# Kernel tuning notes

Measured on AMD Instinct MI355X. Metric: run time of the kernel, lower is better.

The kernel has to match this reference:

```python
"""Hybrid YOCO-style decoder trunk: forgetting-attention (FoX) layers, then multi-head latent attention (MLA) layers that all read ONE shared compressed K/V.

Each layer (post-norm, DeepNorm residual scaling):
  x <- LN(alpha*x + 0.5*SwiGLU_1(x))        first macaron half-step FFN
  x <- LN(alpha*x + Mixer(x))                FoX (first DEPTH//2 layers) or MLA (rest)
  x <- LN(alpha*x + 0.5*SwiGLU_2(x))        second macaron half-step FFN
  x <- LN(alpha*x + sigmoid(x Wg + bg) * (p[i] Wp))   per-layer input embedding
The MLA latent c_kv, decoupled rotary key k_rope and up-projected K_nope / V are computed
once from the residual stream leaving the last FoX layer and reused by every MLA layer.

Inputs:  x (BATCH, SEQ, D_MODEL) float32, p (DEPTH, BATCH, SEQ, PLE_DIM) float32, weights.
Output:  (BATCH, SEQ, D_MODEL).
"""
import jax, jax.numpy as jnp
from jax import lax

D_MODEL = 1024
BATCH = 8
SEQ = 4096
DEPTH = 2

N_A = DEPTH // 2
N_B = DEPTH - N_A
PLE_DIM = 256
FOX_HEADS = 16
FOX_HEAD_DIM = D_MODEL // FOX_HEADS
FOX_IN = 3 * D_MODEL + FOX_HEADS
FOX_GATE_BIAS = 3.0
MLA_HEADS = 16
QK_NOPE_DIM = 128
QK_ROPE_DIM = 64
V_HEAD_DIM = 128
Q_LORA_RANK = 384
KV_LORA_RANK = 256
ROPE_THETA = 10000.0
D_FF = 2816
BLOCK_Q = 128
LN_EPS = 1e-5
RMS_EPS = 1e-6
ALPHA = (2 * DEPTH) ** 0.25
BETA = (8 * DEPTH) ** -0.25


def layer_norm(x, g, b):
    xf = x.astype(jnp.float32)
    mu = jnp.mean(xf, axis=-1, keepdims=True)
    xc = xf - mu
    var = jnp.mean(xc * xc, axis=-1, keepdims=True)
    y = xc * lax.rsqrt(var + LN_EPS) * g.astype(jnp.float32) + b.astype(jnp.float32)
    return y.astype(x.dtype)


def rms_norm(x, g):
    xf = x.astype(jnp.float32)
    y = xf * lax.rsqrt(jnp.mean(xf * xf, axis=-1, keepdims=True) + RMS_EPS) * g.astype(jnp.float32)
    return y.astype(x.dtype)


def post_norm(x, delta, g, b):
    return layer_norm(ALPHA * x + delta, g, b)


def swiglu(x, w_in, w_out):
    h = x @ w_in
    gate, up = h[..., :D_FF], h[..., D_FF:]
    return (jax.nn.silu(gate) * up) @ w_out


def rope_tables(seq_len):
    half = QK_ROPE_DIM // 2
    inv = ROPE_THETA ** (-jnp.arange(half, dtype=jnp.float32) * (2.0 / QK_ROPE_DIM))
    ang = jnp.arange(seq_len, dtype=jnp.float32)[:, None] * inv[None, :]
    return jnp.cos(ang), jnp.sin(ang)


def rope(x, cos, sin):
    half = x.shape[-1] // 2
    xf = x.astype(jnp.float32)
    x1, x2 = xf[..., :half], xf[..., half:]
    return jnp.concatenate([x1 * cos - x2 * sin, x2 * cos + x1 * sin], axis=-1).astype(x.dtype)


def causal_block_attention(score_fn, v):
    '''Causal softmax attention swept over 128-query blocks.
    score_fn(start) -> float32 logits [B,H,BLOCK_Q,S] for queries start..start+BLOCK_Q-1.
    v: [B,S,H,Dv]. Returns [B,S,H,Dv].'''
    B, S, H, Dv = v.shape
    n_blocks = S // BLOCK_Q
    k_pos = jnp.arange(S)

    def one_block(blk):
        start = blk * BLOCK_Q
        s = score_fn(start)
        q_pos = start + jnp.arange(BLOCK_Q)
        s = jnp.where(k_pos[None, :] <= q_pos[:, None], s, -jnp.inf)
        w = jax.nn.softmax(s, axis=-1).astype(v.dtype)
        return jnp.einsum('bhqk,bkhd->bqhd', w, v)

    o = lax.map(one_block, jnp.arange(n_blocks))
    return jnp.moveaxis(o, 0, 1).reshape(B, S, H, Dv)


def fox_mixer(x, w_in, b_f, w_o):
    '''Forgetting attention: logit[t,s] = q_t.k_s/sqrt(d) + sum_{s<j<=t} log f_j, no positional encoding.'''
    B, S, _ = x.shape
    h = x @ w_in
    q = h[..., :D_MODEL].reshape(B, S, FOX_HEADS, FOX_HEAD_DIM)
    k = h[..., D_MODEL:2 * D_MODEL].reshape(B, S, FOX_HEADS, FOX_HEAD_DIM)
    v = h[..., 2 * D_MODEL:3 * D_MODEL].reshape(B, S, FOX_HEADS, FOX_HEAD_DIM)
    f_logit = h[..., 3 * D_MODEL:].astype(jnp.float32) + b_f.astype(jnp.float32)
    cum = jnp.cumsum(jax.nn.log_sigmoid(f_logit), axis=1).transpose(0, 2, 1)
    scale = FOX_HEAD_DIM ** -0.5

    def scores(start):
        qb = lax.dynamic_slice_in_dim(q, start, BLOCK_Q, axis=1)
        cb = lax.dynamic_slice_in_dim(cum, start, BLOCK_Q, axis=2)
        s = jnp.einsum('bqhd,bkhd->bhqk', qb, k).astype(jnp.float32) * scale
        return s + cb[:, :, :, None] - cum[:, :, None, :]

    o = causal_block_attention(scores, v)
    return o.reshape(B, S, D_MODEL) @ w_o


def shared_kv(x, w_down, kv_norm, w_up, cos, sin):
    '''MLA key/value side, computed once from the stream after the last FoX layer.'''
    B, S, _ = x.shape
    h = x @ w_down
    c_kv = rms_norm(h[..., :KV_LORA_RANK], kv_norm)
    k_rope = rope(h[..., KV_LORA_RANK:], cos, sin)
    kv = jnp.einsum('bsc,chd->bshd', c_kv, w_up)
    return kv[..., :QK_NOPE_DIM], k_rope, kv[..., QK_NOPE_DIM:]


def mla_mixer(x, w_dq, q_norm, w_uq, w_o, k_nope, k_rope, v, cos, sin):
    B, S, _ = x.shape
    c_q = rms_norm(x @ w_dq, q_norm)
    q = jnp.einsum('bsc,chd->bshd', c_q, w_uq)
    q_nope = q[..., :QK_NOPE_DIM]
    q_rope = rope(q[..., QK_NOPE_DIM:], cos[:, None, :], sin[:, None, :])
    scale = (QK_NOPE_DIM + QK_ROPE_DIM) ** -0.5

    def scores(start):
        qn = lax.dynamic_slice_in_dim(q_nope, start, BLOCK_Q, axis=1)
        qr = lax.dynamic_slice_in_dim(q_rope, start, BLOCK_Q, axis=1)
        s = jnp.einsum('bqhd,bkhd->bhqk', qn, k_nope) + jnp.einsum('bqhr,bkr->bhqk', qr, k_rope)
        return s.astype(jnp.float32) * scale

    o = causal_block_attention(scores, v)
    return o.reshape(B, S, MLA_HEADS * V_HEAD_DIM) @ w_o


def setup_inputs(seed: int = 0) -> dict:
    key = jax.random.key(seed)
    ks = iter(jax.random.split(key, 32))
    f32 = jnp.float32

    def nrm(shape, fan_in, scale=1.0):
        return jax.random.normal(next(ks), shape, f32) * (scale * fan_in ** -0.5)

    def gain(shape):
        return 1.0 + 0.02 * jax.random.normal(next(ks), shape, f32)

    def small(shape, s=0.02):
        return s * jax.random.normal(next(ks), shape, f32)

    x = jax.random.normal(next(ks), (BATCH, SEQ, D_MODEL), f32)
    p = jax.random.normal(next(ks), (DEPTH, BATCH, SEQ, PLE_DIM), f32)
    ffn1_w_in = nrm((DEPTH, D_MODEL, 2 * D_FF), D_MODEL)
    ffn1_w_out = nrm((DEPTH, D_FF, D_MODEL), D_FF, BETA)
    ffn2_w_in = nrm((DEPTH, D_MODEL, 2 * D_FF), D_MODEL)
    ffn2_w_out = nrm((DEPTH, D_FF, D_MODEL), D_FF, BETA)
    ln_g = gain((DEPTH, 4, D_MODEL))
    ln_b = small((DEPTH, 4, D_MODEL))
    ple_w_gate = nrm((DEPTH, D_MODEL, D_MODEL), D_MODEL)
    ple_b_gate = small((DEPTH, D_MODEL))
    ple_w_proj = nrm((DEPTH, PLE_DIM, D_MODEL), PLE_DIM, BETA)
    fox_w_in = nrm((N_A, D_MODEL, FOX_IN), D_MODEL)
    fox_w_in = fox_w_in.at[:, :, 2 * D_MODEL:3 * D_MODEL].multiply(BETA)
    fox_b_f = FOX_GATE_BIAS + 0.5 * jax.random.normal(next(ks), (N_A, FOX_HEADS), f32)
    fox_w_o = nrm((N_A, D_MODEL, D_MODEL), D_MODEL, BETA)
    mla_w_dq = nrm((N_B, D_MODEL, Q_LORA_RANK), D_MODEL)
    mla_q_norm = gain((N_B, Q_LORA_RANK))
    mla_w_uq = nrm((N_B, Q_LORA_RANK, MLA_HEADS, QK_NOPE_DIM + QK_ROPE_DIM), Q_LORA_RANK)
    mla_w_o = nrm((N_B, MLA_HEADS * V_HEAD_DIM, D_MODEL), MLA_HEADS * V_HEAD_DIM, BETA)
    kv_w_down = nrm((D_MODEL, KV_LORA_RANK + QK_ROPE_DIM), D_MODEL)
    kv_norm = gain((KV_LORA_RANK,))
    kv_w_up = nrm((KV_LORA_RANK, MLA_HEADS, QK_NOPE_DIM + V_HEAD_DIM), KV_LORA_RANK)
    kv_w_up = kv_w_up.at[:, :, QK_NOPE_DIM:].multiply(BETA)
    return {'x': x, 'p': p,
            'ffn1_w_in': ffn1_w_in, 'ffn1_w_out': ffn1_w_out,
            'ffn2_w_in': ffn2_w_in, 'ffn2_w_out': ffn2_w_out,
            'ln_g': ln_g, 'ln_b': ln_b,
            'ple_w_gate': ple_w_gate, 'ple_b_gate': ple_b_gate, 'ple_w_proj': ple_w_proj,
            'fox_w_in': fox_w_in, 'fox_b_f': fox_b_f, 'fox_w_o': fox_w_o,
            'mla_w_dq': mla_w_dq, 'mla_q_norm': mla_q_norm, 'mla_w_uq': mla_w_uq, 'mla_w_o': mla_w_o,
            'kv_w_down': kv_w_down, 'kv_norm': kv_norm, 'kv_w_up': kv_w_up}


def reference(x, p, ffn1_w_in, ffn1_w_out, ffn2_w_in, ffn2_w_out, ln_g, ln_b,
              ple_w_gate, ple_b_gate, ple_w_proj, fox_w_in, fox_b_f, fox_w_o,
              mla_w_dq, mla_q_norm, mla_w_uq, mla_w_o, kv_w_down, kv_norm, kv_w_up):
    S = x.shape[1]
    cos, sin = rope_tables(S)
    k_nope = k_rope = v_shared = None
    for i in range(DEPTH):
        if i == N_A:
            k_nope, k_rope, v_shared = shared_kv(x, kv_w_down, kv_norm, kv_w_up, cos, sin)
        x = post_norm(x, 0.5 * swiglu(x, ffn1_w_in[i], ffn1_w_out[i]), ln_g[i, 0], ln_b[i, 0])
        if i < N_A:
            mix = fox_mixer(x, fox_w_in[i], fox_b_f[i], fox_w_o[i])
        else:
            j = i - N_A
            mix = mla_mixer(x, mla_w_dq[j], mla_q_norm[j], mla_w_uq[j], mla_w_o[j],
                            k_nope, k_rope, v_shared, cos, sin)
        x = post_norm(x, mix, ln_g[i, 1], ln_b[i, 1])
        x = post_norm(x, 0.5 * swiglu(x, ffn2_w_in[i], ffn2_w_out[i]), ln_g[i, 2], ln_b[i, 2])
        gate = jax.nn.sigmoid((x @ ple_w_gate[i] + ple_b_gate[i]).astype(jnp.float32)).astype(x.dtype)
        x = post_norm(x, gate * (p[i] @ ple_w_proj[i]), ln_g[i, 3], ln_b[i, 3])
    return x
```

## Files before the change

### kernel.hip

```cpp
#include <hip/hip_runtime.h>
#include <hip/hip_cooperative_groups.h>
#include <cstdio>
#include <cstdint>
#include <cmath>
namespace cg = cooperative_groups;
#ifndef MULTI_LAUNCH
#define MULTI_LAUNCH 0
#endif
namespace pg8 {
#define PG8_LAS __attribute__((address_space(3)))
typedef unsigned short bf16_t;
typedef short bf16x8 __attribute__((ext_vector_type(8)));
typedef float f32x4 __attribute__((ext_vector_type(4)));
typedef unsigned u32x4 __attribute__((ext_vector_type(4)));
constexpr int BM = 256, BK = 64, HALF = 128, HTB = HALF * BK * 2  , STAGE_BYTES = 8 * HTB, NXCD = 8, WGM = 8;

__host__ __device__ __forceinline__ int lds_byte(int r, int c) { const int st = (r >> 4) * 2 + (c >> 5), rr = r & 15, cc = c & 31, ob = rr * 64 + cc * 2; return st * 1024 + (ob ^ (((ob >> 9) & 1) << 5)); }
__host__ __device__ __forceinline__ void stage_rc(int b, int& R, int& C) { const int st = b / 1024, sb = b % 1024, swz = sb ^ (((sb >> 9) & 1) << 5); R = (st >> 1) * 16 + swz / 64; C = (st & 1) * 32 + (swz % 64) / 2; }
__host__ __device__ __forceinline__ int perm32(int rho) { const int n = rho >> 4, i = rho & 15; return 8 * (i >> 2) + 4 * n + (i & 3); }

struct Unit { int pm, pn; };
struct Gemm { const bf16_t* A; const bf16_t* Bt; int M, N, K; };

struct StaticOrder {
// ... 312 lines not shown
typedef float f32x2_t __attribute__((ext_vector_type(2))); typedef __bf16 bf16x2_t __attribute__((ext_vector_type(2)));
__device__ __forceinline__ unsigned cvtpk(float lo, float hi) { f32x2_t v = {lo, hi}; bf16x2_t b = __builtin_convertvector(v, bf16x2_t); return __builtin_bit_cast(unsigned, b); }
__device__ __forceinline__ s16x4 vtr(const ALAS unsigned char* p) { return __builtin_bit_cast(s16x4, __builtin_amdgcn_ds_read_tr16_b64_v4i16((ALAS s16x4*)p)); }

template <int DQK, int DN, int DV, bool BIAS>
__device__ __forceinline__ void attn_unit(ALAS unsigned char* lds, const unsigned char* wsb, unsigned qoff, int qp, unsigned knoff, int knp, unsigned kroff, int krp,
                                          unsigned voff, int vp, unsigned ooff, int op, const float* nb, int q0) {
    constexpr int KP = DQK * 2 + 16, KBUF = 64 * KP, VBUF = 64 * DV * 2, OFF_V = 2 * KBUF, OFF_B = OFF_V + 2 * VBUF;
    constexpr int NKN = DN / 64, NKR = (DQK - DN) / 64, NVC = DV / 64, NST = DQK / 16, NDB = DV / 32;
    int tid_ = threadIdx.x; asm volatile("" : "+v"(tid_));
    const int tid = tid_, lane = tid & 63, r32 = lane & 31, hi = lane >> 5; const int wid = __builtin_amdgcn_readfirstlane(tid >> 6);
    const int NT = (q0 + 256) / 64;
    const int qrow = q0 + 32 * wid + r32, qmin = q0 + 32 * wid, qmax = qmin + 31;
    const int skey = tid >> 3, sc = tid & 7;
    const unsigned lkn = (unsigned)(skey * knp * 2 + sc * 16), lkr = (unsigned)(skey * krp * 2 + sc * 16), lv = (unsigned)(skey * vp * 2 + sc * 16);
    const unsigned tkn = 64u * (unsigned)knp * 2u, tkr = 64u * (unsigned)krp * 2u, tv = 64u * (unsigned)vp * 2u;
    u32x4 kreg[NKN + NKR], vreg[NVC]; f32x4 breg = (f32x4){0.f, 0.f, 0.f, 0.f};
#define ATT_LOADK(t) do { \
    _Pragma("unroll") for (int i_ = 0; i_ < NKN; ++i_) kreg[i_] = *(const u32x4*)(wsb + (size_t)(knoff + (unsigned)(t) * tkn + lkn) + i_ * 128); \
    _Pragma("unroll") for (int i_ = 0; i_ < NKR; ++i_) kreg[NKN + i_] = *(const u32x4*)(wsb + (size_t)(kroff + (unsigned)(t) * tkr + lkr) + i_ * 128); \
    if (BIAS) { if (tid < 16) breg = *(const f32x4*)(nb + 64 * (t) + 4 * tid); } } while (0)
#define ATT_LOADV(t) do { \
    _Pragma("unroll") for (int i_ = 0; i_ < NVC; ++i_) vreg[i_] = *(const u32x4*)(wsb + (size_t)(voff + (unsigned)(t) * tv + lv) + i_ * 128); } while (0)
#define ATT_STORE(buf) do { \
    _Pragma("unroll") for (int i_ = 0; i_ < NKN + NKR; ++i_) *(ALAS u32x4*)(lds + (buf) * KBUF + skey * KP + sc * 16 + i_ * 128) = kreg[i_]; \
    _Pragma("unroll") for (int i_ = 0; i_ < NVC; ++i_) *(ALAS u32x4*)(lds + OFF_V + (buf) * VBUF + (2 * i_ + (sc >> 2)) * 4096 + skey * 64 + (sc & 3) * 16) = vreg[i_]; \
    if (BIAS) { if (tid < 16) *(ALAS f32x4*)(lds + OFF_B + (buf) * 256 + tid * 16) = breg; } } while (0)
    ATT_LOADK(0); ATT_LOADV(0);
    bf16x8 qr[NST];
#pragma unroll
    for (int st = 0; st < NST; ++st) qr[st] = *(const bf16x8*)(wsb + (size_t)(qoff + (unsigned)(qrow * qp * 2 + 16 * hi)) + 32 * st);
    f32x16 o[NDB];
#pragma unroll
    for (int db = 0; db < NDB; ++db)
#pragma unroll
        for (int r = 0; r < 16; ++r) o[db][r] = 0.f;
    float mrun = -INFINITY, lrun = 0.f;
    ATT_STORE(0);
    __syncthreads();
    for (int t = 0; t < NT; ++t) {
        const int buf = t & 1;
        if (t + 1 < NT) ATT_LOADK(t + 1);
        if (64 * t <= qmax) {
            const ALAS unsigned char* kb = lds + buf * KBUF + r32 * KP + hi * 16;
            f32x16 p0, p1;
#pragma unroll
            for (int r = 0; r < 16; ++r) { p0[r] = 0.f; p1[r] = 0.f; }
#pragma unroll
            for (int st = 0; st < NST; ++st) {
                const bf16x8 k0 = *(const ALAS bf16x8*)(kb + st * 32), k1 = *(const ALAS bf16x8*)(kb + 32 * KP + st * 32);
                p0 = __builtin_amdgcn_mfma_f32_32x32x16_bf16(k0, qr[st], p0, 0, 0, 0);
                p1 = __builtin_amdgcn_mfma_f32_32x32x16_bf16(k1, qr[st], p1, 0, 0, 0);
            }
            if (BIAS) {
                const ALAS float* bb = (const ALAS float*)(lds + OFF_B + buf * 256);
#pragma unroll
                for (int g = 0; g < 4; ++g) { const f32x4 b0 = *(const ALAS f32x4*)(bb + 8 * g + 4 * hi), b1 = *(const ALAS f32x4*)(bb + 32 + 8 * g + 4 * hi);
#pragma unroll
                    for (int e = 0; e < 4; ++e) { p0[4 * g + e] += b0[e]; p1[4 * g + e] += b1[e]; } }
            }
            if (64 * t + 63 > qmin) {
#pragma unroll
                for (int r = 0; r < 16; ++r) { const int key = 64 * t + (r & 3) + 8 * (r >> 2) + 4 * hi;
                    if (key > qrow) p0[r] = -INFINITY; if (key + 32 > qrow) p1[r] = -INFINITY; }
            }
            float mx = fmaxf(p0[0], p1[0]);
#pragma unroll
            for (int r = 1; r < 16; ++r) mx = fmaxf(mx, fmaxf(p0[r], p1[r]));
            mx = fmaxf(mx, __shfl_xor(mx, 32));
            const float mn = fmaxf(mrun, mx), al = __builtin_amdgcn_exp2f(mrun - mn);
            mrun = mn;
            float sum = 0.f;
#pragma unroll
            for (int r = 0; r < 16; ++r) { p0[r] = __builtin_amdgcn_exp2f(p0[r] - mn); p1[r] = __builtin_amdgcn_exp2f(p1[r] - mn); sum += p0[r] + p1[r]; }
            lrun = lrun * al + sum;
            if (__any(al != 1.0f)) {
#pragma unroll
                for (int db = 0; db < NDB; ++db)
#pragma unroll
                    for (int r = 0; r < 16; ++r) o[db][r] *= al;
            }
            u32x4 pw[4];
#pragma unroll
            for (int s = 0; s < 2; ++s) {
                pw[s] = (u32x4){cvtpk(p0[8 * s], p0[8 * s + 1]), cvtpk(p0[8 * s + 2], p0[8 * s + 3]), cvtpk(p0[8 * s + 4], p0[8 * s + 5]), cvtpk(p0[8 * s + 6], p0[8 * s + 7])};
                pw[2 + s] = (u32x4){cvtpk(p1[8 * s], p1[8 * s + 1]), cvtpk(p1[8 * s + 2], p1[8 * s + 3]), cvtpk(p1[8 * s + 4], p1[8 * s + 5]), cvtpk(p1[8 * s + 6], p1[8 * s + 7])};
            }
            __builtin_amdgcn_sched_barrier(0);
            if (t + 1 < NT) ATT_LOADV(t + 1);
            const ALAS unsigned char* vb = lds + OFF_V + buf * VBUF + ((lane >> 4) & 1) * 32 + (lane & 3) * 8 + (4 * hi + ((lane & 15) >> 2)) * 64;
#pragma unroll
            for (int db = 0; db < NDB; ++db)
#pragma unroll
                for (int s = 0; s < 4; ++s) {
                    const s16x4 lo = vtr(vb + db * 4096 + s * 1024), hh = vtr(vb + db * 4096 + s * 1024 + 512);
                    const bf16x8 vf = (bf16x8){lo[0], lo[1], lo[2], lo[3], hh[0], hh[1], hh[2], hh[3]};
                    o[db] = __builtin_amdgcn_mfma_f32_32x32x16_bf16(vf, __builtin_bit_cast(bf16x8, pw[s]), o[db], 0, 0, 0);
                    if (s == 3) __builtin_amdgcn_sched_barrier(0);
                }
        }
        if (t + 1 < NT) { if (64 * t > qmax) ATT_LOADV(t + 1); ATT_STORE(buf ^ 1); }
        __syncthreads();
    }
    const float lt = lrun + __shfl_xor(lrun, 32), inv = 1.0f / lt;
    bf16_t* orow = (bf16_t*)(const_cast<unsigned char*>(wsb) + (size_t)(ooff + (unsigned)(qrow * op * 2 + 8 * hi)));
#pragma unroll
    for (int db = 0; db < NDB; ++db)
#pragma unroll
        for (int g = 0; g < 4; ++g) { u32x2 w; w.x = cvtpk(o[db][4 * g] * inv, o[db][4 * g + 1] * inv); w.y = cvtpk(o[db][4 * g + 2] * inv, o[db][4 * g + 3] * inv);
            *(u32x2*)(orow + 32 * db + 8 * g) = w; }
#undef ATT_LOADK
#undef ATT_LOADV
#undef ATT_STORE
}
}
#define LAS __attribute__((address_space(3)))
typedef unsigned short bf16;
typedef float f32x4 __attribute__((ext_vector_type(4)));
typedef float f32x2 __attribute__((ext_vector_type(2)));
typedef unsigned u32x4 __attribute__((ext_vector_type(4)));
typedef unsigned u32x2 __attribute__((ext_vector_type(2)));
constexpr int NB = 8, SEQ = 4096, DM = 1024, MT = NB * SEQ, DFF = 2816, PLED = 256, MH = MT / 2;
constexpr float ALPHA = 1.4142135623730951f, LN_EPS = 1e-5f, RMS_EPS = 1e-6f, LOG2E = 1.4426950408889634f;
constexpr size_t MiB = 1u << 20, QMiB = 1u << 18;
constexpr size_t WS_FIN = 0;
constexpr size_t WS_FOUT = 44 * MiB;
constexpr size_t WS_PG = 66 * MiB;
constexpr size_t WS_PP = 70 * MiB;
constexpr size_t WS_FOXIN = 71 * MiB;
constexpr size_t WS_FOXO = 71 * MiB + 26 * QMiB;
constexpr size_t WS_DQ = WS_FOXO + 2 * MiB;
constexpr size_t WS_UQ = WS_DQ + 1 * MiB;
constexpr size_t WS_MO = WS_UQ + 9 * QMiB;
constexpr size_t WS_KVD = WS_MO + 4 * MiB;
constexpr size_t WS_KVUP = WS_KVD + 1 * MiB;
constexpr size_t WS_RCOS = 90 * MiB, WS_RSIN = 90 * MiB + 2 * QMiB;
constexpr size_t WS_STATS = 91 * MiB;
constexpr size_t WS_CTL = 91 * MiB + 2 * QMiB;
constexpr size_t CTL_BYTES = 64 * 1024;
constexpr size_t WS_XB = 92 * MiB;
constexpr size_t WS_CKV = 156 * MiB;
constexpr size_t WS_KROPE = 172 * MiB;
constexpr size_t WS_CQB = 176 * MiB;
constexpr size_t WS_R = 200 * MiB;
constexpr size_t WS_H = WS_R;
constexpr size_t WS_KVDF = WS_R + 176 * MiB;
constexpr size_t WS_FQ = WS_R, WS_FK = WS_R + 64 * MiB, WS_FV = WS_R + 128 * MiB, WS_FLOG = WS_R + 192 * MiB, WS_FNB = WS_R + 194 * MiB;
constexpr size_t WS_PBF = WS_R, WS_PPA = WS_R + 16 * MiB;
constexpr size_t WS_CQF = WS_R;
constexpr size_t WS_QM = WS_R, WS_KN = WS_R + 96 * MiB, WS_VV = WS_R + 160 * MiB, WS_OO = WS_R + 224 * MiB;
constexpr size_t WS_END = 512 * MiB;
static_assert(WS_KVUP + 2 * MiB <= WS_RCOS && WS_OO + 64 * MiB <= WS_END && WS_KVDF + 64 * MiB <= WS_END, "ws map");

constexpr int LDS_BYTES = 147456;
constexpr int NPHASE = 30;

struct Args { const float* in[21]; float* out; unsigned char* ws; int lo, hi, G, pad; };
static_assert(sizeof(Args) == 200, "Args layout");
__device__ const double ROPE_INV[32] = {1.0, 0.7498942093324559, 0.5623413251903491, 0.4216965034285822, 0.31622776601683794, 0.23713737056616552, 0.1778279410038923, 0.1333521432163324, 0.1, 0.07498942093324558, 0.05623413251903491, 0.042169650342858224, 0.03162277660168379, 0.023713737056616554, 0.01778279410038923, 0.01333521432163324, 0.01, 0.007498942093324558, 0.005623413251903491, 0.004216965034285823, 0.0031622776601683794, 0.0023713737056616554, 0.0017782794100389228, 0.001333521432163324, 0.001, 0.0007498942093324559, 0.0005623413251903491, 0.00042169650342858224, 0.00031622776601683794, 0.00023713737056616554, 0.00017782794100389227, 0.0001333521432163324};

__device__ __forceinline__ unsigned f2bf(float f) { unsigned u = __builtin_bit_cast(unsigned, f); return (u + 0x7fffu + ((u >> 16) & 1u)) >> 16; }
__device__ __forceinline__ unsigned pk2(float lo, float hi) { return f2bf(lo) | (f2bf(hi) << 16); }
__device__ __forceinline__ float wave_sum(float v) {
#pragma unroll
    for (int o = 1; o < 64; o <<= 1) v += __shfl_xor(v, o);
    return v;
}
struct Ctx { int tid, lane, wave, vcu, G, gw, NGW, bx; LAS unsigned char* lds; };

__device__ __forceinline__ int dst_row(int n, int mode) {
    if (mode == 1) { const int up = n >= DFF ? 1 : 0, j = n - up * DFF; return (j >> 7) * 256 + up * 128 + (j & 127); }
    if (mode == 2) { const int h = n / 192, w = n % 192; if (w < 128) return n; const int i = w - 128; return h * 192 + 128 + 2 * (i & 31) + (i >> 5); }
    return n;
}
__device__ __forceinline__ void transpose_mat(const Ctx& C, const float* W, int K, int N, bf16* WT, int mode) {
    LAS float* scr = (LAS float*)(C.lds + C.wave * 16384);
    const int nblk = (N + 31) / 32, nitems = (K / 64) * nblk, lane = C.lane;
    for (int it = C.gw; it < nitems; it += C.NGW) {
        const int kb = it / nblk, nb = it % nblk, k0 = 64 * kb, n0 = 32 * nb;
        const int nn = n0 + (lane & 31);
#pragma unroll 8
        for (int i = 0; i < 32; ++i) { const int kk = 2 * i + (lane >> 5); scr[kk * 33 + (lane & 31)] = nn < N ? W[(size_t)(k0 + kk) * N + nn] : 0.f; }
        asm volatile("s_waitcnt lgkmcnt(0)" ::: "memory");
        const int c = lane & 7;
#pragma unroll
        for (int j = 0; j < 4; ++j) { const int nl = (lane >> 3) + 8 * j, n = n0 + nl; const LAS float* s = scr + (8 * c) * 33 + nl;
            u32x4 o; o.x = pk2(s[0 * 33], s[1 * 33]); o.y = pk2(s[2 * 33], s[3 * 33]); o.z = pk2(s[4 * 33], s[5 * 33]); o.w = pk2(s[6 * 33], s[7 * 33]);
            if (n < N) *(u32x4*)(WT + (size_t)dst_row(n, mode) * K + k0 + 8 * c) = o; }
        asm volatile("s_waitcnt lgkmcnt(0)" ::: "memory");
    }
}
__device__ __forceinline__ void zero_rows(const Ctx& C, bf16* WT, int K, int r0, int r1) {
    const size_t n16 = (size_t)(r1 - r0) * K / 8; u32x4* p = (u32x4*)(WT + (size_t)r0 * K);
    for (size_t i = (size_t)C.gw * 64 + C.lane; i < n16; i += (size_t)C.NGW * 64) p[i] = (u32x4){0u, 0u, 0u, 0u};
}
__device__ __forceinline__ void cvt_rows(const Ctx& C, const float* src, bf16* dst, size_t n) {
    const size_t n8 = n / 8;
    for (size_t i = (size_t)C.gw * 64 + C.lane; i < n8; i += (size_t)C.NGW * 64) { const f32x4 a = *(const f32x4*)(src + 8 * i), b = *(const f32x4*)(src + 8 * i + 4);
        *(u32x4*)(dst + 8 * i) = (u32x4){pk2(a.x, a.y), pk2(a.z, a.w), pk2(b.x, b.y), pk2(b.z, b.w)}; }
}
__device__ __forceinline__ void rope_tables(const Ctx& C, float* rc, float* rs) {
    for (int idx = C.gw * 64 + C.lane; idx < SEQ * 32; idx += C.NGW * 64) {
        const int pos = idx >> 5, i = idx & 31; const double ang = (double)pos * ROPE_INV[i];
        const double k = __builtin_rint(ang * 0.15915494309189535); double r = __builtin_fma(-k, 6.283185307179586, ang); r = __builtin_fma(-k, 2.4492935982947064e-16, r);
        const double r2 = r * r; double sn = 0.0, cs = 0.0;
#pragma unroll
        for (int n = 16; n >= 1; --n) { sn = (1.0 - sn) * (r2 * (1.0 / (double)((2 * n) * (2 * n + 1)))); cs = (1.0 - cs) * (r2 * (1.0 / (double)((2 * n - 1) * (2 * n)))); }
        rs[idx] = (float)(r * (1.0 - sn)); rc[idx] = (float)(1.0 - cs);
    }
}
__device__ __forceinline__ void ln_phase(const Ctx& C, float* Y, const float* g, const float* b, bf16* XB, float* stats, bool final_) {
    const f32x4* g4 = (const f32x4*)g + C.lane; const f32x4* b4 = (const f32x4*)b + C.lane;
    for (int m = C.gw; m < MT; m += C.NGW) {
        f32x4* yr = (f32x4*)(Y + (size_t)m * DM) + C.lane;
        f32x4 v[4]; float s = 0.f;
#pragma unroll
        for (int j = 0; j < 4; ++j) { v[j] = yr[64 * j]; s += (v[j].x + v[j].y) + (v[j].z + v[j].w); }
        const float mean = wave_sum(s) * (1.f / DM); float s2 = 0.f;
#pragma unroll
        for (int j = 0; j < 4; ++j) { const f32x4 d = v[j] - mean; s2 += (d.x * d.x + d.y * d.y) + (d.z * d.z + d.w * d.w); }
        const float rstd = 1.f / sqrtf(wave_sum(s2) * (1.f / DM) + LN_EPS);
        if (final_) {
#pragma unroll
            for (int j = 0; j < 4; ++j) yr[64 * j] = (v[j] - mean) * rstd * g4[64 * j] + b4[64 * j];
        } else {
            if (C.lane == 0) *(f32x2*)(stats + 2 * (size_t)m) = (f32x2){mean, rstd};
            u32x2* o8 = (u32x2*)(XB + (size_t)m * DM) + C.lane;
#pragma unroll
            for (int j = 0; j < 4; ++j) { const f32x4 x = (v[j] - mean) * rstd * g4[64 * j] + b4[64 * j]; o8[64 * j] = (u32x2){pk2(x.x, x.y), pk2(x.z, x.w)}; }
        }
    }
}
__device__ __forceinline__ float logsig(float z) { return fminf(z, 0.f) - log1pf(expf(-fabsf(z))); }
__device__ __forceinline__ void scan_phase(const Ctx& C, const float* __restrict__ flog, const float* __restrict__ bfv, float* __restrict__ nbo) {
    if (C.wave != 0) return;
    for (int bh = C.vcu; bh < NB * 16; bh += C.G) {
        const int bb = bh >> 4, h = bh & 15; const float bias = bfv[h];
        const float* src = flog + ((size_t)bb * SEQ + C.lane) * 16 + h;
        float* dst = nbo + (size_t)bh * SEQ + C.lane;
        double carry = 0.0;
        for (int c0 = 0; c0 < 64; c0 += 16) {
            float v[16];
#pragma unroll
            for (int i = 0; i < 16; ++i) v[i] = src[(size_t)(c0 + i) * 64 * 16];
#pragma unroll
            for (int i = 0; i < 16; ++i) {
                double x = (double)logsig(v[i] + bias);
#pragma unroll
                for (int o = 1; o < 64; o <<= 1) { const double t = __shfl_up(x, o); if (C.lane >= o) x += t; }
                x += carry;
                dst[(c0 + i) * 64] = (float)(-x * 1.4426950408889634);
                carry = __shfl(x, 63);
            }
        }
    }
}
__device__ __forceinline__ void kvpost_phase(const Ctx& C, const float* kvd, const float* kvn, const float* rc, const float* rs, bf16* ckv, bf16* krope) {
    const f32x4 gn = *((const f32x4*)kvn + C.lane);
    for (int m = C.gw; m < MT; m += C.NGW) {
        const float* row = kvd + (size_t)m * 512;
        const f32x4 v = *((const f32x4*)row + C.lane);
        const float ss = wave_sum((v.x * v.x + v.y * v.y) + (v.z * v.z + v.w * v.w));
        const float rr = 1.f / sqrtf(ss * (1.f / 256.f) + RMS_EPS);
        *((u32x2*)(ckv + (size_t)m * 256) + C.lane) = (u32x2){pk2(v.x * rr * gn.x, v.y * rr * gn.y), pk2(v.z * rr * gn.z, v.w * rr * gn.w)};
        if (C.lane < 32) { const int pos = m & (SEQ - 1); const float x1 = row[256 + C.lane], x2 = row[288 + C.lane], c = rc[pos * 32 + C.lane], s = rs[pos * 32 + C.lane];
            *((unsigned*)(krope + (size_t)m * 64) + C.lane) = pk2(x1 * c - x2 * s, x2 * c + x1 * s); }
    }
}
__device__ __forceinline__ void cqpost_phase(const Ctx& C, const float* cq, const float* qn, bf16* cqb) {
    const f32x2 g0 = *((const f32x2*)qn + C.lane), g1 = *((const f32x2*)qn + 64 + C.lane), g2 = *((const f32x2*)qn + 128 + C.lane);
    for (int m = C.gw; m < MT; m += C.NGW) {
        const f32x2* row = (const f32x2*)(cq + (size_t)m * 512) + C.lane;
        const f32x2 a = row[0], b = row[64], c = row[128];
        const float ss = wave_sum((a.x * a.x + a.y * a.y) + (b.x * b.x + b.y * b.y) + (c.x * c.x + c.y * c.y));
        const float rr = 1.f / sqrtf(ss * (1.f / 384.f) + RMS_EPS);
        unsigned* o = (unsigned*)(cqb + (size_t)m * 384) + C.lane;
        o[0] = pk2(a.x * rr * g0.x, a.y * rr * g0.y); o[64] = pk2(b.x * rr * g1.x, b.y * rr * g1.y); o[128] = pk2(c.x * rr * g2.x, c.y * rr * g2.y);
    }
}
template <int OFF_> __device__ __forceinline__ const float* kargb() {
#if defined(__HIP_DEVICE_COMPILE__)
    const auto kp = __builtin_amdgcn_kernarg_segment_ptr(); const float* r;
    asm volatile("s_load_dwordx2 %0, %1, %2\n\ts_waitcnt lgkmcnt(0)" : "=s"(r) : "s"(kp), "i"(OFF_) : "memory"); return r;
#else
    return nullptr;
#endif
}
template <int OFF_> __device__ __forceinline__ int kargi() {
#if defined(__HIP_DEVICE_COMPILE__)
    const auto kp = __builtin_amdgcn_kernarg_segment_ptr(); int r;
    asm volatile("s_load_dword %0, %1, %2\n\ts_waitcnt lgkmcnt(0)" : "=s"(r) : "s"(kp), "i"(OFF_) : "memory"); return r;
#else
    return 0;
#endif
}
template <class Epi> __device__ __forceinline__ void run_gemm(LAS unsigned char* lds, const bf16* A, const bf16* Bt, int M, int N, int K, int G, int bx, const Epi& E) {
    asm volatile("" : "+s"(K));
    pg8::Gemm g{A, Bt, M, N, K}; pg8::StaticOrder S; S.init(M, N, G, bx);
    pg8::gemm_phase<Epi, pg8::StaticOrder, true, true>(lds, g, S, E);
}

__global__ void __launch_bounds__(512, 2) fwd(Args a) {
    __shared__ __attribute__((aligned(16))) unsigned char lds_raw[LDS_BYTES];
    LAS unsigned char* lds = (LAS unsigned char*)lds_raw;
    const int lo = a.lo, hi = a.hi;
#define PH_BEGIN Ctx C; { int bx_ = blockIdx.x; asm volatile("" : "+s"(bx_)); C.tid = threadIdx.x; asm volatile("" : "+v"(C.tid)); C.lane = C.tid & 63; C.wave = __builtin_amdgcn_readfirstlane(C.tid >> 6); C.G = kargi<192>(); \
        C.vcu = (C.G % 8 == 0) ? (bx_ % 8) * (C.G / 8) + bx_ / 8 : bx_; C.gw = C.vcu * 8 + C.wave; C.NGW = C.G * 8; C.lds = lds; C.bx = bx_; } \
        unsigned char* ws = (unsigned char*)kargb<176>(); float* Y = (float*)kargb<168>()
#define KARG(k) kargb<(k) * 8>()
#define x_in KARG(0)
#define p_in KARG(1)
#define ln_g KARG(6)
#define ln_b KARG(7)
#define XB ((bf16*)(ws + WS_XB))
#define H ((bf16*)(ws + WS_H))
#define STATS ((float*)(ws + WS_STATS))
#define RC ((float*)(ws + WS_RCOS))
#define RS ((float*)(ws + WS_RSIN))
#define WFIN(l, f) ((bf16*)(ws + WS_FIN + (size_t)((l) * 2 + (f)) * 11 * MiB))
#define WFOUT(l, f) ((bf16*)(ws + WS_FOUT + (size_t)((l) * 2 + (f)) * 22 * QMiB))
#define WPG(l) ((bf16*)(ws + WS_PG + (size_t)(l) * 2 * MiB))
#define WPP(l) ((bf16*)(ws + WS_PP + (size_t)(l) * 2 * QMiB))
#define LNG(l, k) (ln_g + ((l) * 4 + (k)) * DM)
#define LNB(l, k) (ln_b + ((l) * 4 + (k)) * DM)
#ifndef PHASE_MASK
#define PHASE_MASK 0xffffffffull
#endif
#define IN(k) ((((unsigned long long)PHASE_MASK >> (k)) & 1ull) && lo <= (k) && (k) < hi)
#define SEAM(k) do { if ((k) + 1 < hi) { cg::this_grid().sync(); } } while (0)

    if (IN(0)) { PH_BEGIN;
        for (int l = 0; l < 2; ++l) {
            transpose_mat(C, KARG(2) + (size_t)l * DM * 2 * DFF, DM, 2 * DFF, WFIN(l, 0), 1);
            transpose_mat(C, KARG(4) + (size_t)l * DM * 2 * DFF, DM, 2 * DFF, WFIN(l, 1), 1);
            transpose_mat(C, KARG(3) + (size_t)l * DFF * DM, DFF, DM, WFOUT(l, 0), 0);
            transpose_mat(C, KARG(5) + (size_t)l * DFF * DM, DFF, DM, WFOUT(l, 1), 0);
            transpose_mat(C, KARG(8) + (size_t)l * DM * DM, DM, DM, WPG(l), 0);
            transpose_mat(C, KARG(10) + (size_t)l * PLED * DM, PLED, DM, WPP(l), 0);
        }
        transpose_mat(C, KARG(11), DM, 3088, (bf16*)(ws + WS_FOXIN), 0);
        zero_rows(C, (bf16*)(ws + WS_FOXIN), DM, 3088, 3328);
        transpose_mat(C, KARG(13), DM, DM, (bf16*)(ws + WS_FOXO), 0);
        transpose_mat(C, KARG(14), DM, 384, (bf16*)(ws + WS_DQ), 0);
        zero_rows(C, (bf16*)(ws + WS_DQ), DM, 384, 512);
        transpose_mat(C, KARG(16), 384, 3072, (bf16*)(ws + WS_UQ), 2);
        transpose_mat(C, KARG(17), 2048, DM, (bf16*)(ws + WS_MO), 0);
        transpose_mat(C, KARG(18), DM, 320, (bf16*)(ws + WS_KVD), 0);
        zero_rows(C, (bf16*)(ws + WS_KVD), DM, 320, 512);
        transpose_mat(C, KARG(20), 256, 4096, (bf16*)(ws + WS_KVUP), 0);
        cvt_rows(C, x_in, XB, (size_t)MT * DM);
        rope_tables(C, RC, RS);
        __syncthreads();
        SEAM(0);
    }
#pragma unroll
    for (int l = 0; l < 2; ++l) {
        const int P = 1 + (l == 0 ? 0 : 13);
        if (l == 0) {
            if (IN(1)) { PH_BEGIN; run_gemm(lds, XB, WFIN(0, 0), MT, 2 * DFF, DM, C.G, C.bx, pg8::EpiSwiGLU{H, DFF}); SEAM(1); }
            if (IN(2)) { PH_BEGIN; run_gemm(lds, H, WFOUT(0, 0), MT, DM, DFF, C.G, C.bx, pg8::EpiRes{Y, x_in, STATS, nullptr, nullptr, ALPHA, 0.5f, 0, 0}); SEAM(2); }
            if (IN(3)) { PH_BEGIN; ln_phase(C, Y, LNG(0, 0), LNB(0, 0), XB, STATS, false); SEAM(3); }
#define FQ ((bf16*)(ws + WS_FQ))
#define FK ((bf16*)(ws + WS_FK))
#define FV ((bf16*)(ws + WS_FV))
#define FLOG ((float*)(ws + WS_FLOG))
#define FNB ((float*)(ws + WS_FNB))
            if (IN(4)) { PH_BEGIN; run_gemm(lds, XB, (bf16*)(ws + WS_FOXIN), MT, 3328, DM, C.G, C.bx, pg8::EpiFox{FQ, FK, FV, FLOG, 0.125f * LOG2E}); SEAM(4); }
            if (IN(5)) { PH_BEGIN; scan_phase(C, FLOG, KARG(12), FNB); SEAM(5); }
            if (IN(6)) { PH_BEGIN;
                for (int v = C.vcu; v < 256; v += C.G) { const int bh = v >> 1, s = v & 1, bb = bh >> 4, h = bh & 15; const unsigned base = (unsigned)(((size_t)bb * SEQ * DM + h * 64) * 2);
                    for (int j = 0; j < 8; ++j) { const int gi = j >> 1, qb = (j & 1) ? 4 * gi + 3 - s : 4 * gi + s;
                        att::attn_unit<64, 64, 64, true>(lds, ws, (unsigned)WS_FQ + base, DM, (unsigned)WS_FK + base, DM, 0u, 0, (unsigned)WS_FV + base, DM, (unsigned)WS_FQ + base, DM, FNB + (size_t)bh * SEQ, qb * 256); } }
                SEAM(6);
            }
            if (IN(7)) { PH_BEGIN; run_gemm(lds, FQ, (bf16*)(ws + WS_FOXO), MT, DM, DM, C.G, C.bx, pg8::EpiRes{Y, nullptr, STATS, LNG(0, 0), LNB(0, 0), ALPHA, 1.0f, 1, 0}); SEAM(7); }
            if (IN(8)) { PH_BEGIN; ln_phase(C, Y, LNG(0, 1), LNB(0, 1), XB, STATS, false); SEAM(8); }
        } else {
#define CKV ((bf16*)(ws + WS_CKV))
#define KROPE ((bf16*)(ws + WS_KROPE))
#define CQB ((bf16*)(ws + WS_CQB))
#define KVDF ((float*)(ws + WS_KVDF))
#define CQF ((float*)(ws + WS_CQF))
#define QM ((bf16*)(ws + WS_QM))
#define KN ((bf16*)(ws + WS_KN))
#define VV ((bf16*)(ws + WS_VV))
#define OO ((bf16*)(ws + WS_OO))
            const float qs = 0.07216878364870322f * LOG2E;
            if (IN(14)) { PH_BEGIN; run_gemm(lds, XB, (bf16*)(ws + WS_KVD), MT, 512, DM, C.G, C.bx, pg8::EpiF32{KVDF, 512});
                          run_gemm(lds, XB, WFIN(1, 0), MT, 2 * DFF, DM, C.G, C.bx, pg8::EpiSwiGLU{H, DFF}); SEAM(14); }
            if (IN(15)) { PH_BEGIN; kvpost_phase(C, KVDF, KARG(19), RC, RS, CKV, KROPE);
                          run_gemm(lds, H, WFOUT(1, 0), MT, DM, DFF, C.G, C.bx, pg8::EpiRes{Y, nullptr, STATS, LNG(0, 3), LNB(0, 3), ALPHA, 0.5f, 1, 0}); SEAM(15); }
            if (IN(16)) { PH_BEGIN; ln_phase(C, Y, LNG(1, 0), LNB(1, 0), XB, STATS, false); SEAM(16); }
            if (IN(17)) { PH_BEGIN; run_gemm(lds, XB, (bf16*)(ws + WS_DQ), MT, 512, DM, C.G, C.bx, pg8::EpiF32{CQF, 512}); SEAM(17); }
            if (IN(18)) { PH_BEGIN; cqpost_phase(C, CQF, KARG(15), CQB); SEAM(18); }
#pragma unroll
            for (int hf = 0; hf < 2; ++hf) {
                const int pg = hf == 0 ? 19 : 21, pa = hf == 0 ? 20 : 22;
                if (IN(pg)) { PH_BEGIN;
                    if (hf == 1) run_gemm(lds, OO, (bf16*)(ws + WS_MO), MH, DM, 2048, C.G, C.bx, pg8::EpiRes{Y, nullptr, STATS, LNG(1, 0), LNB(1, 0), ALPHA, 1.0f, 1, 0});
                    run_gemm(lds, CQB + (size_t)hf * MH * 384, (bf16*)(ws + WS_UQ), MH, 3072, 384, C.G, C.bx, pg8::EpiQ{QM, RC, RS, qs});
                    run_gemm(lds, CKV + (size_t)hf * MH * 256, (bf16*)(ws + WS_KVUP), MH, 4096, 256, C.G, C.bx, pg8::EpiKV{KN, VV});
                    SEAM(pg);
                }
                if (IN(pa)) { PH_BEGIN;
                    for (int v = C.vcu; v < 256; v += C.G) { const int bh = v >> 2, s = v & 3, bl = bh >> 4, h = bh & 15; const unsigned lrow = (unsigned)bl * SEQ, grow = (unsigned)(4 * hf + bl) * SEQ;
                        for (int j = 0; j < 4; ++j) { const int gi = j >> 1, qb = (j & 1) ? 8 * gi + 7 - s : 8 * gi + s;
                            att::attn_unit<192, 128, 128, false>(lds, ws, (unsigned)WS_QM + (lrow * 3072 + h * 192) * 2, 3072, (unsigned)WS_KN + (lrow * 2048 + h * 128) * 2, 2048, (unsigned)WS_KROPE + grow * 64 * 2, 64,
                                                                 (unsigned)WS_VV + (lrow * 2048 + h * 128) * 2, 2048, (unsigned)WS_OO + (lrow * 2048 + h * 128) * 2, 2048, nullptr, qb * 256); } }
                    SEAM(pa);
                }
            }
            if (IN(23)) { PH_BEGIN; run_gemm(lds, OO, (bf16*)(ws + WS_MO), MH, DM, 2048, C.G, C.bx, pg8::EpiRes{Y, nullptr, STATS, LNG(1, 0), LNB(1, 0), ALPHA, 1.0f, 1, MH}); SEAM(23); }
            if (IN(24)) { PH_BEGIN; ln_phase(C, Y, LNG(1, 1), LNB(1, 1), XB, STATS, false); SEAM(24); }
        }
        const int Q0 = l == 0 ? 9 : 25;
        if (IN(Q0)) { PH_BEGIN; run_gemm(lds, XB, WFIN(l, 1), MT, 2 * DFF, DM, C.G, C.bx, pg8::EpiSwiGLU{H, DFF}); SEAM(Q0); }
        if (IN(Q0 + 1)) { PH_BEGIN; run_gemm(lds, H, WFOUT(l, 1), MT, DM, DFF, C.G, C.bx, pg8::EpiRes{Y, nullptr, STATS, LNG(l, 1), LNB(l, 1), ALPHA, 0.5f, 1, 0}); SEAM(Q0 + 1); }
        if (IN(Q0 + 2)) { PH_BEGIN; ln_phase(C, Y, LNG(l, 2), LNB(l, 2), XB, STATS, false); cvt_rows(C, p_in + (size_t)l * MT * PLED, (bf16*)(ws + WS_PBF), (size_t)MT * PLED); SEAM(Q0 + 2); }
        if (IN(Q0 + 3)) { PH_BEGIN; bf16* PPA = (bf16*)(ws + WS_PPA);
            run_gemm(lds, (bf16*)(ws + WS_PBF), WPP(l), MT, DM, PLED, C.G, C.bx, pg8::EpiBf16P{PPA, DM});
            run_gemm(lds, XB, WPG(l), MT, DM, DM, C.G, C.bx, pg8::EpiPle{Y, STATS, LNG(l, 2), LNB(l, 2), KARG(9) + l * DM, PPA, ALPHA}); SEAM(Q0 + 3); }
        if (IN(Q0 + 4)) { PH_BEGIN; ln_phase(C, Y, LNG(l, 3), LNB(l, 3), XB, STATS, l == 1); SEAM(Q0 + 4); }
        (void)P;
    }
}

extern "C" void kernel_launch(void* const* d_in, const int* in_sizes, int n_in, void* d_out, int out_size, void* d_ws, size_t ws_size, hipStream_t stream) {
    static int grid = 0;
    if (grid == 0) {
        if (n_in != 21 || out_size != MT * DM || ws_size < WS_END) { fprintf(stderr, "kernel_launch: unexpected shapes: n_in %d out %d ws %zu (need %zu)\n", n_in, out_size, ws_size, (size_t)WS_END); grid = -1; return; }
        int dev = 0, cus = 0;
        if (hipGetDevice(&dev) != hipSuccess || hipDeviceGetAttribute(&cus, hipDeviceAttributeMultiprocessorCount, dev) != hipSuccess) { grid = -1; return; }
        int per_cu = 0;
        if (hipOccupancyMaxActiveBlocksPerMultiprocessor(&per_cu, (const void*)fwd, 512, 0) != hipSuccess || per_cu < 1) fprintf(stderr, "kernel_launch: occupancy query says %d\n", per_cu);
        (void)hipGetLastError();
        grid = cus;
    }
    if (grid < 0) return;
    Args a{};
    for (int i = 0; i < 21; ++i) a.in[i] = (const float*)d_in[i];
    a.out = (float*)d_out; a.ws = (unsigned char*)d_ws; a.G = grid;
#if MULTI_LAUNCH
    for (int ph = 0; ph < NPHASE; ++ph) { a.lo = ph; a.hi = ph + 1; hipLaunchKernelGGL(fwd, dim3(grid), dim3(512), 0, stream, a); }
#else
    a.lo = 0; a.hi = NPHASE;
    void* args[] = {&a};
    hipError_t e = hipLaunchCooperativeKernel((const void*)fwd, dim3(grid), dim3(512), args, 0, stream);
    if (e != hipSuccess) fprintf(stderr, "cooperative launch failed: %s (grid %d)\n", hipGetErrorString(e), grid);
#endif
}
```

Baseline: 6.212 ms.

## Replace cooperative grid sync with hierarchical per-XCD atomic barrier

```diff
diff --git a/kernel.hip b/kernel.hip
--- a/kernel.hip
+++ b/kernel.hip
@@ -488,7 +488,7 @@
 constexpr size_t WS_END = 512 * MiB;
 static_assert(WS_KVUP + 2 * MiB <= WS_RCOS && WS_OO + 64 * MiB <= WS_END && WS_KVDF + 64 * MiB <= WS_END, "ws map");
 
-constexpr int LDS_BYTES = 147456;
+constexpr int LDS_BYTES = 147456, LDS_BAR_OFF = 131072 + 1024;
 constexpr int NPHASE = 30;
 
 struct Args { const float* in[21]; float* out; unsigned char* ws; int lo, hi, G, pad; };
@@ -614,6 +614,74 @@
         o[0] = pk2(a.x * rr * g0.x, a.y * rr * g0.y); o[64] = pk2(b.x * rr * g1.x, b.y * rr * g1.y); o[128] = pk2(c.x * rr * g2.x, c.y * rr * g2.y);
     }
 }
+#define XB_TMO      128
+#define XB_XCNT(j)  (256  + 64 * (j))
+#define XB_XSUB(j)  (1280 + 64 * (j))
+#define XB_XGEN(j)  (2304 + 64 * (j))
+#define XB_TOP      3328
+#define XB_TOPGEN   3392
+#define XCD_BAR_WORDS 3456
+#define XB_SPIN_CAP (1u << 18)
+
+__device__ __forceinline__ unsigned xb_ld(unsigned* p)              { return __hip_atomic_load(p, __ATOMIC_RELAXED, __HIP_MEMORY_SCOPE_AGENT); }
+__device__ __forceinline__ unsigned xb_add(unsigned* p, unsigned v) { return __hip_atomic_fetch_add(p, v, __ATOMIC_RELAXED, __HIP_MEMORY_SCOPE_AGENT); }
+__device__ __forceinline__ unsigned xb_xcc_id() { return (unsigned)__builtin_amdgcn_s_getreg((3 << 11) | 20) & 0xFu; }
+#define XB_SPIN(cond, bar) do { unsigned _sp = 0; while (cond) { __builtin_amdgcn_s_sleep(1); \
+    if ((++_sp & 255u) == 0u) { if (xb_ld(&(bar)[XB_TMO])) break; if (_sp > XB_SPIN_CAP) { atomicAdd(&(bar)[XB_TMO], 1u); break; } } } } while (0)
+
+struct XcdBarrier {
+    unsigned* bar; unsigned x;
+    volatile LAS unsigned* st;
+};
+
+__device__ __forceinline__ XcdBarrier xcd_barrier_post(unsigned* bar, volatile LAS unsigned* st) {
+    XcdBarrier b; b.bar = bar; b.x = xb_xcc_id(); b.st = st;
+    if (threadIdx.x == 0) (void)xb_add(&bar[XB_XCNT(b.x)], 1u);
+    return b;
+}
+__device__ __forceinline__ void xcd_barrier_complete(unsigned* bar, unsigned x, unsigned& nloc, unsigned& nx) {
+    const unsigned G = gridDim.x * gridDim.y * gridDim.z;
+    unsigned sum, cnt, mine, sp = 0u;
+    for (;;) {
+        sum = 0u; cnt = 0u; mine = 0u;
+#pragma unroll
+        for (unsigned j = 0; j < 16; ++j) { const unsigned c = xb_ld(&bar[XB_XCNT(j)]); sum += c; cnt += (c > 0u) ? 1u : 0u; mine = (j == x) ? c : mine; }
+        if (sum == G) break;
+        __builtin_amdgcn_s_sleep(1);
+        if ((++sp & 255u) == 0u) { if (xb_ld(&bar[XB_TMO])) break; if (sp > XB_SPIN_CAP) { atomicAdd(&bar[XB_TMO], 1u); break; } }
+    }
+    nloc = mine > 0u ? mine : 1u; nx = cnt > 0u ? cnt : 1u;
+}
+
+__device__ __forceinline__ void xcd_barrier(const XcdBarrier& b) {
+    asm volatile("s_waitcnt vmcnt(0)" ::: "memory");
+    __syncthreads();
+    if (threadIdx.x == 0) {
+        unsigned* bar = b.bar;
+        __builtin_amdgcn_s_waitcnt(0);
+        unsigned nloc = b.st[0], nx = b.st[1];
+        if (nloc == 0u) { xcd_barrier_complete(bar, b.x, nloc, nx); b.st[0] = nloc; b.st[1] = nx; }
+        const unsigned old = xb_add(&bar[XB_XSUB(b.x)], 1u);
+        const unsigned gen = old / nloc;
+        if (old + 1u == (gen + 1u) * nloc) {
+            __builtin_amdgcn_fence(__ATOMIC_RELEASE, "agent");
+            asm volatile("s_waitcnt vmcnt(0)" ::: "memory");
+            const unsigned og = xb_add(&bar[XB_TOP], 1u);
+            const unsigned tg = og / nx;
+            if (og + 1u == (tg + 1u) * nx) xb_add(&bar[XB_TOPGEN], 1u);
+            else XB_SPIN(xb_ld(&bar[XB_TOPGEN]) == tg, bar);
+            __builtin_amdgcn_fence(__ATOMIC_ACQUIRE, "agent");
+            xb_add(&bar[XB_XGEN(b.x)], 1u);
+            asm volatile("s_waitcnt vmcnt(0)" ::: "memory");
+        } else {
+            XB_SPIN(xb_ld(&bar[XB_XGEN(b.x)]) == gen, bar);
+            __builtin_amdgcn_fence(__ATOMIC_ACQUIRE, "agent");
+            asm volatile("s_waitcnt vmcnt(0)" ::: "memory");
+        }
+    }
+    __syncthreads();
+}
+
 template <int OFF_> __device__ __forceinline__ const float* kargb() {
 #if defined(__HIP_DEVICE_COMPILE__)
     const auto kp = __builtin_amdgcn_kernarg_segment_ptr(); const float* r;
@@ -640,6 +708,9 @@
     __shared__ __attribute__((aligned(16))) unsigned char lds_raw[LDS_BYTES];
     LAS unsigned char* lds = (LAS unsigned char*)lds_raw;
     const int lo = a.lo, hi = a.hi;
+    if (threadIdx.x < 4) ((LAS unsigned*)(lds + LDS_BAR_OFF))[threadIdx.x] = 0u;
+    __syncthreads();
+    if (hi - lo > 1) (void)xcd_barrier_post((unsigned*)(a.ws + WS_CTL), (volatile LAS unsigned*)(lds + LDS_BAR_OFF));
 #define PH_BEGIN Ctx C; { int bx_ = blockIdx.x; asm volatile("" : "+s"(bx_)); C.tid = threadIdx.x; asm volatile("" : "+v"(C.tid)); C.lane = C.tid & 63; C.wave = __builtin_amdgcn_readfirstlane(C.tid >> 6); C.G = kargi<192>(); \
         C.vcu = (C.G % 8 == 0) ? (bx_ % 8) * (C.G / 8) + bx_ / 8 : bx_; C.gw = C.vcu * 8 + C.wave; C.NGW = C.G * 8; C.lds = lds; C.bx = bx_; } \
         unsigned char* ws = (unsigned char*)kargb<176>(); float* Y = (float*)kargb<168>()
@@ -663,7 +734,7 @@
 #define PHASE_MASK 0xffffffffull
 #endif
 #define IN(k) ((((unsigned long long)PHASE_MASK >> (k)) & 1ull) && lo <= (k) && (k) < hi)
-#define SEAM(k) do { if ((k) + 1 < hi) { cg::this_grid().sync(); } } while (0)
+#define SEAM(k) do { if ((k) + 1 < hi) { if ((k) == 0) cg::this_grid().sync(); else { XcdBarrier b_; b_.bar = (unsigned*)(ws + WS_CTL); b_.x = xb_xcc_id(); b_.st = (volatile LAS unsigned*)(lds + LDS_BAR_OFF); xcd_barrier(b_); } } } while (0)
 
     if (IN(0)) { PH_BEGIN;
         for (int l = 0; l < 2; ++l) {
@@ -773,6 +844,7 @@
         grid = cus;
     }
     if (grid < 0) return;
+    if (hipMemsetAsync((char*)d_ws + WS_CTL, 0, CTL_BYTES, stream) != hipSuccess) { fprintf(stderr, "kernel_launch: memset failed\n"); return; }
     Args a{};
     for (int i = 0; i < 21; ++i) a.in[i] = (const float*)d_in[i];
     a.out = (float*)d_out; a.ws = (unsigned char*)d_ws; a.G = grid;
```

Result: faster. 5.694 ms (-8.3%).
